# Kernel tuning notes

Measured on AMD Instinct MI355X. Metric: run time of the kernel, lower is better.

## Reference

```python
import math
import jax, jax.numpy as jnp
from jax import lax
import numpy as np

D_MODEL = 1024
BATCH = 16
SEQ = 2048
DEPTH = 2

CTX_LEN = 256
GRID_W = 64
BR_W = D_MODEL
HG_H = 8
HG_DK = BR_W // HG_H
HG_DV = BR_W // HG_H
GDN_H = 8
GDN_DK = BR_W // GDN_H
GDN_DV = BR_W // GDN_H
GDN_QKV = 2 * GDN_H * GDN_DK + GDN_H * GDN_DV
ML_H = 4
ML_DV = BR_W // ML_H
ML_DK = ML_DV // 2
HG_CHUNK = 32
CHUNK = 64
CONV_K = 3
EPS = 1e-6

IN_LAYOUT = (
    ("hg_q", HG_H * HG_DK), ("hg_i", HG_H * HG_DV),
    ("hg_fg_fwd", HG_H * HG_DK), ("hg_fg_bwd", HG_H * HG_DK), ("hg_z", HG_H * HG_DV),
    ("gdn_qkv", GDN_QKV), ("gdn_z", GDN_H * GDN_DV),
    ("gdn_beta_fwd", GDN_H), ("gdn_beta_bwd", GDN_H), ("gdn_a_fwd", GDN_H), ("gdn_a_bwd", GDN_H),
    ("ml_q", ML_H * ML_DK), ("ml_k", ML_H * ML_DK), ("ml_v", ML_H * ML_DV),
    ("ml_o", ML_H * ML_DV), ("ml_z", ML_H * ML_DV),
    ("ml_ig_fwd", ML_H), ("ml_ig_bwd", ML_H), ("ml_fg_fwd", ML_H), ("ml_fg_bwd", ML_H),
    ("gate_0", D_MODEL), ("gate_1", D_MODEL), ("gate_2", D_MODEL),
)
IN_NAMES = tuple(name for name, _ in IN_LAYOUT)
IN_OFFSETS = tuple(int(o) for o in np.cumsum([w for _, w in IN_LAYOUT])[:-1])
IN_DIM = int(sum(w for _, w in IN_LAYOUT))


F32 = jnp.float32


def rmsnorm(x, g):
    xf = x.astype(F32)
    y = xf * lax.rsqrt(jnp.mean(xf * xf, axis=-1, keepdims=True) + EPS)
    return (y * g.astype(F32)).astype(x.dtype)


def l2norm(a):
    return a * lax.rsqrt(jnp.sum(a * a, axis=-1, keepdims=True) + EPS)


def heads(a, n):
    B, T, _ = a.shape
    return a.reshape(B, T, n, -1).transpose(0, 2, 1, 3).astype(F32)


def gates(a):
    return jnp.swapaxes(a, 1, 2).astype(F32)


def head_norm(o, g):
    B, H, T, d = o.shape
    y = rmsnorm(o, g.reshape(H, 1, d))
    return y.transpose(0, 2, 1, 3).reshape(B, T, H * d)


def to_chunks(a, size):
    B, H, T = a.shape[:3]
    return jnp.moveaxis(a.reshape(B, H, T // size, size, *a.shape[3:]), 2, 0)


def from_chunks(a):
    a = jnp.moveaxis(a, 0, 2)
    B, H, n, C = a.shape[:4]
    return a.reshape(B, H, n * C, *a.shape[4:])


def adaln(cvec, w, b):
    m = jax.nn.silu(cvec) @ w + b
    return jnp.split(m, 3, axis=-1)


def conv_grid(a, w, rows):
    B, L, C = a.shape
    y = lax.conv_general_dilated(a.reshape(B, rows, GRID_W, C), w[:, :, None, :].astype(a.dtype),
                                 (1, 1), ((1, 1), (1, 1)),
                                 dimension_numbers=("NHWC", "HWIO", "NHWC"), feature_group_count=C)
    return y.reshape(B, L, C)


def conv_seq(a, w):
    C = a.shape[-1]
    return lax.conv_general_dilated(a, w[1][:, None, :].astype(a.dtype), (1,), ((1, 1),),
                                    dimension_numbers=("NWC", "WIO", "NWC"), feature_group_count=C)


def project(h, w_in, conv_w, rows):
    proj = h @ w_in
    p = dict(zip(IN_NAMES, jnp.split(proj, IN_OFFSETS, axis=-1)))
    qkv = p["gdn_qkv"]
    qkv = conv_grid(qkv, conv_w, rows) if rows is not None else conv_seq(qkv, conv_w)
    p["gdn_qkv"] = jax.nn.silu(qkv)
    return p


def bidir(scan_fn, ctx_fwd, lat_fwd, ctx_bwd, lat_bwd, state0):
    rev = lambda arrs: tuple(jnp.flip(a, axis=2) for a in arrs)
    o_cf, s_f = scan_fn(*ctx_fwd, state0)
    o_lf, _ = scan_fn(*lat_fwd, s_f)
    o_cb, s_b = scan_fn(*rev(ctx_bwd), state0)
    o_lb, _ = scan_fn(*rev(lat_bwd), s_b)
    return o_cf + jnp.flip(o_cb, axis=2), o_lf + jnp.flip(o_lb, axis=2)


def hgrn2_scan(q, k, v, logf, s0):
    causal = jnp.tril(jnp.ones((HG_CHUNK, HG_CHUNK), dtype=bool))[:, :, None]
    b = jnp.cumsum(to_chunks(logf, HG_CHUNK), axis=-2)

    def step(S, xs):
        qc, kc, vc, bc = xs
        o = jnp.einsum('bhtd,bhdv->bhtv', qc * jnp.exp(bc), S)
        dec = jnp.exp(jnp.where(causal, bc[:, :, :, None, :] - bc[:, :, None, :, :], -jnp.inf))
        att = jnp.einsum('bhtd,bhsd,bhtsd->bhts', qc, kc, dec)
        o = o + jnp.einsum('bhts,bhsv->bhtv', att, vc)
        b_end = bc[:, :, -1:, :]
        S = jnp.exp(b_end[:, :, 0, :, None]) * S + jnp.einsum('bhsd,bhsv->bhdv', kc * jnp.exp(b_end - bc), vc)
        return S, o

    S, o = lax.scan(step, s0, (to_chunks(q, HG_CHUNK), to_chunks(k, HG_CHUNK), to_chunks(v, HG_CHUNK), b))
    return from_chunks(o), S


def hgrn2_branch(p_ctx, p_lat, lb, onorm):
    lbh = lb.reshape(HG_H, 1, HG_DK)

    def stream(p):
        q, v = heads(p["hg_q"], HG_H), heads(p["hg_i"], HG_H)
        def direction(d):
            fx = heads(p["hg_fg_" + d], HG_H)
            logf = jnp.logaddexp(jnp.log(lbh), jnp.log1p(-lbh) + jax.nn.log_sigmoid(fx))
            k = (1.0 - lbh) * jax.nn.sigmoid(-fx)
            return (q, k, v, logf)
        return direction("fwd"), direction("bwd")

    (cf, cb), (lf, lbw) = stream(p_ctx), stream(p_lat)
    B = p_ctx["hg_q"].shape[0]
    s0 = jnp.zeros((B, HG_H, HG_DK, HG_DV), F32)
    o_c, o_l = bidir(hgrn2_scan, cf, lf, cb, lbw, s0)
    fin = lambda o, p: (head_norm(o, onorm) * jax.nn.silu(p["hg_z"].astype(F32))).astype(p["hg_z"].dtype)
    return fin(o_c, p_ctx), fin(o_l, p_lat)


def gdn_scan(q, k, v, beta, g, s0):
    q, k, v = to_chunks(q, CHUNK), to_chunks(k, CHUNK), to_chunks(v, CHUNK)
    beta, g = to_chunks(beta, CHUNK), to_chunks(g, CHUNK)
    G = jnp.cumsum(g, axis=-1)
    incl = jnp.tril(jnp.ones((CHUNK, CHUNK), dtype=bool))
    strict = jnp.tril(jnp.ones((CHUNK, CHUNK), dtype=bool), -1)
    L = jnp.exp(jnp.where(incl, G[..., :, None] - G[..., None, :], -jnp.inf))
    kb = k * beta[..., None]
    A = jnp.eye(CHUNK, dtype=F32) + jnp.where(strict, jnp.einsum('...td,...sd->...ts', kb, k) * L, 0.0)
    u = lax.linalg.triangular_solve(A, v * beta[..., None], left_side=True, lower=True, unit_diagonal=True)
    w = lax.linalg.triangular_solve(A, kb * jnp.exp(G)[..., None], left_side=True, lower=True, unit_diagonal=True)
    att = jnp.einsum('...td,...sd->...ts', q, k) * L
    qd = q * jnp.exp(G)[..., None]
    kd = k * jnp.exp(G[..., -1:] - G)[..., None]
    g_end = jnp.exp(G[..., -1])

    def step(S, xs):
        qd_c, kd_c, u_c, w_c, att_c, ge_c = xs
        v_new = u_c - jnp.einsum('bhtd,bhdv->bhtv', w_c, S)
        o = jnp.einsum('bhtd,bhdv->bhtv', qd_c, S) + jnp.einsum('bhts,bhsv->bhtv', att_c, v_new)
        S = ge_c[..., None, None] * S + jnp.einsum('bhsd,bhsv->bhdv', kd_c, v_new)
        return S, o

    S, o = lax.scan(step, s0, (qd, kd, u, w, att, g_end))
    return from_chunks(o), S


def gdn_branch(p_ctx, p_lat, a_log, dt_bias, onorm):
    qk_w = GDN_H * GDN_DK

    def stream(p):
        q, k, v = jnp.split(p["gdn_qkv"], [qk_w, 2 * qk_w], axis=-1)
        q = l2norm(heads(q, GDN_H)) * (GDN_DK ** -0.5)
        k = l2norm(heads(k, GDN_H))
        v = heads(v, GDN_H)
        def direction(d, i):
            beta = jax.nn.sigmoid(gates(p["gdn_beta_" + d]))
            g = -jnp.exp(a_log[i].astype(F32))[:, None] * jax.nn.softplus(
                gates(p["gdn_a_" + d]) + dt_bias[i].astype(F32)[:, None])
            return (q, k, v, beta, g)
        return direction("fwd", 0), direction("bwd", 1)

    (cf, cb), (lf, lbw) = stream(p_ctx), stream(p_lat)
    B = p_ctx["gdn_qkv"].shape[0]
    s0 = jnp.zeros((B, GDN_H, GDN_DK, GDN_DV), F32)
    o_c, o_l = bidir(gdn_scan, cf, lf, cb, lbw, s0)
    fin = lambda o, p: (head_norm(o, onorm) * jax.nn.silu(p["gdn_z"].astype(F32))).astype(p["gdn_z"].dtype)
    return fin(o_c, p_ctx), fin(o_l, p_lat)


def mlstm_scan(q, k, v, ig, lf, state0):
    q, k, v = to_chunks(q, CHUNK), to_chunks(k, CHUNK), to_chunks(v, CHUNK)
    ig, lf = to_chunks(ig, CHUNK), to_chunks(lf, CHUNK)
    incl = jnp.tril(jnp.ones((CHUNK, CHUNK), dtype=bool))
    F = jnp.cumsum(lf, axis=-1)
    D = jnp.where(incl, F[..., :, None] - F[..., None, :] + ig[..., None, :], -jnp.inf)
    D_max = jnp.max(D, axis=-1)
    qk = jnp.einsum('...td,...sd->...ts', q, k)
    F_end = F[..., -1]
    a = F_end[..., None] - F + ig
    a_max = jnp.max(a, axis=-1)

    def step(carry, xs):
        Cs, ns, ms = carry
        q_c, k_c, v_c, F_c, D_c, Dm_c, qk_c, a_c, am_c, Fe_c = xs
        inter = F_c + ms[..., None]
        mt = jnp.maximum(inter, Dm_c)
        wi = jnp.exp(inter - mt)
        P = jnp.exp(D_c - mt[..., None]) * qk_c
        num = wi[..., None] * jnp.einsum('bhtd,bhdv->bhtv', q_c, Cs) + jnp.einsum('bhts,bhsv->bhtv', P, v_c)
        den = wi * jnp.einsum('bhtd,bhd->bht', q_c, ns) + jnp.sum(P, axis=-1)
        h = num / jnp.maximum(jnp.abs(den), jnp.exp(-mt))[..., None]
        m_new = jnp.maximum(Fe_c + ms, am_c)
        ws = jnp.exp(a_c - m_new[..., None])
        dec = jnp.exp(Fe_c + ms - m_new)
        kw = k_c * ws[..., None]
        Cs = dec[..., None, None] * Cs + jnp.einsum('bhsd,bhsv->bhdv', kw, v_c)
        ns = dec[..., None] * ns + jnp.sum(kw, axis=-2)
        return (Cs, ns, m_new), h

    state, h = lax.scan(step, state0, (q, k, v, F, D, D_max, qk, a, a_max, F_end))
    return from_chunks(h), state


def mlstm_branch(p_ctx, p_lat, i_bias, f_bias, onorm):
    def stream(p):
        q = heads(p["ml_q"], ML_H) * (ML_DK ** -0.5)
        k, v = heads(p["ml_k"], ML_H), heads(p["ml_v"], ML_H)
        def direction(d, i):
            ig = gates(p["ml_ig_" + d]) + i_bias[i].astype(F32)[:, None]
            lf = jax.nn.log_sigmoid(gates(p["ml_fg_" + d]) + f_bias[i].astype(F32)[:, None])
            return (q, k, v, ig, lf)
        return direction("fwd", 0), direction("bwd", 1)

    (cf, cb), (lf, lbw) = stream(p_ctx), stream(p_lat)
    B = p_ctx["ml_q"].shape[0]
    s0 = (jnp.zeros((B, ML_H, ML_DK, ML_DV), F32), jnp.zeros((B, ML_H, ML_DK), F32), jnp.zeros((B, ML_H), F32))
    o_c, o_l = bidir(mlstm_scan, cf, lf, cb, lbw, s0)
    fin = lambda o, p: (head_norm(o, onorm) * jax.nn.sigmoid(p["ml_o"].astype(F32))
                        * jax.nn.silu(p["ml_z"].astype(F32))).astype(p["ml_z"].dtype)
    return fin(o_c, p_ctx), fin(o_l, p_lat)


def merge(branches, p, w_br, w_o):
    y = 0.0
# ... rest of the reference not shown
```

## Files before the change

kernel.hip:

```cpp
#include <hip/hip_runtime.h>
#include <hip/hip_bf16.h>
#include <hip/hip_cooperative_groups.h>
#include <cstdio>
namespace cg = cooperative_groups;

#define REP_PRE 1
#define REP_GIN 1
#define REP_SCAN 1
#define REP_MRG 1
#define REP_SYNC 0
#ifndef COOP
#define COOP 1
#endif

typedef unsigned short u16;
using bf16x8 = __attribute__((ext_vector_type(8))) short;
using f32x4 = __attribute__((ext_vector_type(4))) float;

constexpr int D = 1024;
constexpr int NB = 16;
constexpr int SEQ = 2048;
constexpr int CTX = 256;
constexpr int TPB = SEQ + CTX;
constexpr int GB = 4;
// ... 73 lines not shown
      int nn = (tid >> 6) + 4 * i, kk = tid & 63;
      dst[(long)(n0 + nn) * D + k0 + kk] = f2bf(tile[kk][nn]);
    }
    __syncthreads();
  }
}

__device__ void ph_prep_small(const Params& p) {
  int gt = blockIdx.x * blockDim.x + otid(), gs = gridDim.x * blockDim.x;
  for (int i = gt; i < 17 * D + 2 * D; i += gs) {
    if (i < 16 * D) p.silc[i] = siluf_(p.c[i]);
    else if (i < 17 * D) p.silc[i] = siluf_(p.c_ctx[i - 16 * D]);
    else {
      int j = i - 17 * D;
      if (j < D) p.lb[j] = 0.f;
      else { int ch = j - D; p.lb[j] = sigmoidf_(p.hg_lb[D + ch] - p.hg_lb[ch]); }
    }
  }
}

__device__ void ph_mod(const Params& p, char* smem) {
  float (*red)[17][64] = (float (*)[17][64])smem;
  const int tid = otid();
  const int kq = __builtin_amdgcn_readfirstlane(tid >> 6), cc = tid & 63;
  for (int u = blockIdx.x; u < 96; u += gridDim.x) {
    int l = u / 48, col = (u % 48) * 64 + cc;
    float acc[17];
#pragma unroll
    for (int r = 0; r < 17; ++r) acc[r] = 0.f;
    const float* w = p.ada_w + (long)l * D * 3072 + col;
    for (int k = kq * 256; k < kq * 256 + 256; ++k) {
      float wv = w[(long)k * 3072];
#pragma unroll
      for (int r = 0; r < 17; ++r) acc[r] += p.silc[r * D + k] * wv;
    }
#pragma unroll
    for (int r = 0; r < 17; ++r) red[kq][r][cc] = acc[r];
    __syncthreads();
    for (int i = tid; i < 17 * 64; i += 256) {
      int r = i / 64, c2 = i % 64;
      int colo = (u % 48) * 64 + c2;
      float s = red[0][r][c2] + red[1][r][c2] + red[2][r][c2] + red[3][r][c2] + p.ada_b[l * 3072 + colo];
      p.mod[((long)l * 17 + r) * 3072 + colo] = s;
    }
    __syncthreads();
  }
}

__device__ void ph_prenorm(const Params& p, int l, int g) {
  const int tid = otid();
  const int lane = tid & 63;
  const int gw = blockIdx.x * 4 + (tid >> 6), nw = gridDim.x * 4;
  for (int row = gw; row < TG; row += nw) {
    int bl = row / TPB, pp = row % TPB, b = g * GB + bl;
    const float* src; int mrow;
    if (pp < CTX) { src = (l == 0 ? p.ctx : p.ctxs) + ((long)b * CTX + pp) * D; mrow = 16; }
    else { src = (l == 0 ? p.x : p.out) + ((long)b * SEQ + (pp - CTX)) * D; mrow = b; }
    const float* md = p.mod + ((long)l * 17 + mrow) * 3072;
    float4 v[4]; float ss = 0.f;
#pragma unroll
    for (int i = 0; i < 4; ++i) {
      v[i] = ((const float4*)src)[lane + 64 * i];
      ss += v[i].x * v[i].x + v[i].y * v[i].y + v[i].z * v[i].z + v[i].w * v[i].w;
    }
    ss = wave_sum(ss);
    float rs = rsqrtf(ss * (1.f / D) + 1e-6f);
#pragma unroll
    for (int i = 0; i < 4; ++i) {
      int idx = (lane + 64 * i) * 4;
      float4 g4 = *(const float4*)(p.norm_g + l * D + idx);
      float4 sh = *(const float4*)(md + idx);
      float4 sc = *(const float4*)(md + D + idx);
      float h0 = v[i].x * rs * g4.x * (1.f + sc.x) + sh.x;
      float h1 = v[i].y * rs * g4.y * (1.f + sc.y) + sh.y;
      float h2 = v[i].z * rs * g4.z * (1.f + sc.z) + sh.z;
      float h3 = v[i].w * rs * g4.w * (1.f + sc.w) + sh.w;
      uint2 o; o.x = pack2(h0, h1); o.y = pack2(h2, h3);
      *(uint2*)(p.hbuf + (long)row * D + idx) = o;
    }
  }
}

template <int NF>
__device__ __forceinline__ void gemm_kloop(const u16* Ag, long lda, const u16* Bg, long ldb, int K, char* smem, f32x4 (&acc)[4][NF]) {
  const int tid = otid();
  const int wid = tid >> 6, lane = tid & 63, wr = wid >> 1, wc = wid & 1, fr = lane & 15, fq = lane >> 4;
  constexpr int ASZ = 128 * 128;
  constexpr int BSZ = NF * 32 * 128;
  const int lrow = tid >> 3, cs = tid & 7;
  const int cg_ = cs ^ ((lrow >> 1) & 7);
  const u16* Ap = Ag + (long)lrow * lda + cg_ * 8;
  const u16* Bp = Bg + (long)lrow * ldb + cg_ * 8;
  const int nt = K / 64;
#define GK_ISSUE(T, S)                                                                                                   \
  {                                                                                                                      \
    char* _SA = smem + (S) * (ASZ + BSZ); char* _SB = _SA + ASZ;                                                         \
    _Pragma("unroll") for (int _i = 0; _i < 4; ++_i)                                                                     \
      __builtin_amdgcn_global_load_lds((const unsigned*)(Ap + (long)_i * 32 * lda + (T) * 64),                           \
                                       (__attribute__((address_space(3))) unsigned*)(_SA + _i * 4096 + tid * 16), 16, 0, 0); \
    _Pragma("unroll") for (int _i = 0; _i < NF; ++_i)                                                                    \
      __builtin_amdgcn_global_load_lds((const unsigned*)(Bp + (long)_i * 32 * ldb + (T) * 64),                           \
                                       (__attribute__((address_space(3))) unsigned*)(_SB + _i * 4096 + tid * 16), 16, 0, 0); \
  }
  GK_ISSUE(0, 0)
  const int swz = (fr >> 1) & 7;
  for (int t = 0; t < nt; ++t) {
    asm volatile("s_waitcnt vmcnt(0)" ::: "memory");
    __syncthreads();
    if (t + 1 < nt) GK_ISSUE(t + 1, (t + 1) & 1)
    const char* SA = smem + (t & 1) * (ASZ + BSZ); const char* SB = SA + ASZ;
#pragma unroll
    for (int kk = 0; kk < 2; ++kk) {
      bf16x8 At[4], Bl[NF];
      const int co = ((kk * 4 + fq) ^ swz) * 16;
#pragma unroll
      for (int m = 0; m < 4; ++m) At[m] = *(const bf16x8*)(SA + (wr * 64 + m * 16 + fr) * 128 + co);
#pragma unroll
      for (int n = 0; n < NF; ++n) Bl[n] = *(const bf16x8*)(SB + (wc * NF * 16 + n * 16 + fr) * 128 + co);
#pragma unroll
      for (int m = 0; m < 4; ++m)
#pragma unroll
        for (int n = 0; n < NF; ++n) acc[m][n] = __builtin_amdgcn_mfma_f32_16x16x32_bf16(Bl[n], At[m], acc[m][n], 0, 0, 0);
    }
  }
#undef GK_ISSUE
}

__device__ void ph_gemm_in(const Params& p, char* smem) {
  const int tid = otid();
  const int wid = tid >> 6, lane = tid & 63, wr = wid >> 1, wc = wid & 1, fr = lane & 15, fq = lane >> 4;
  for (int t = blockIdx.x; t < 72 * 129; t += gridDim.x) {
    int nt = t / 72, mt = t % 72;
    f32x4 acc[4][4];
#pragma unroll
    for (int m = 0; m < 4; ++m)
#pragma unroll
      for (int n = 0; n < 4; ++n) acc[m][n] = f32x4{0.f, 0.f, 0.f, 0.f};
    gemm_kloop<4>(p.hbuf + (long)mt * 128 * D, D, p.WinT + (long)nt * 128 * D, D, D, smem, acc);
    if (nt < 128) {
      u16* dbase; long dld; int cb;
      if (nt >= 40 && nt < 64) { dbase = p.obuf + (long)TG * 3072; dld = 3072; cb = (nt - 40) * 128; }
      else { dbase = p.proj; dld = PLD; cb = nt * 128; }
#pragma unroll
      for (int m = 0; m < 4; ++m) {
        int row = mt * 128 + wr * 64 + m * 16 + fr;
#pragma unroll
        for (int n = 0; n < 4; ++n) {
          int col = cb + wc * 64 + n * 16 + fq * 4;
          uint2 o; o.x = pack2(acc[m][n][0], acc[m][n][1]); o.y = pack2(acc[m][n][2], acc[m][n][3]);
          *(uint2*)(dbase + (long)row * dld + col) = o;
        }
      }
    } else if (wc == 0) {
#pragma unroll
      for (int m = 0; m < 4; ++m) {
        int row = mt * 128 + wr * 64 + m * 16 + fr;
#pragma unroll
        for (int n = 0; n < 4; ++n) {
          int col = n * 16 + fq * 4;
          *(float4*)(p.gates + (long)row * GLD + col) = float4{acc[m][n][0], acc[m][n][1], acc[m][n][2], acc[m][n][3]};
        }
      }
    }
  }
}

__device__ void ph_conv(const Params& p, int l) {
  const int tid = otid();
  const int lane = tid & 63;
  const int gw = blockIdx.x * 4 + (tid >> 6), nw = gridDim.x * 4;
  const u16* stg = p.obuf + (long)TG * 3072;
  for (int task = gw; task < TG * 8; task += nw) {
    int row = task >> 3, h = task & 7;
    int bl = row / TPB, t = row % TPB;
    int part = lane >> 4, c8 = lane & 15;
    int chn = part * 1024 + h * 128 + c8 * 8;
    float val[8];
#pragma unroll
    for (int e = 0; e < 8; ++e) val[e] = 0.f;
    if (part < 3) {
      const float* cwb = p.gdn_conv + (long)l * 9 * 3072 + chn;
      if (t < CTX) {
#pragma unroll
        for (int jj = 0; jj < 3; ++jj) {
          int tt = t + jj - 1;
          if (tt >= 0 && tt < CTX) {
            uint4 raw = *(const uint4*)(stg + (long)(bl * TPB + tt) * 3072 + chn);
            float xv[8]; unpack8(raw, xv);
            float4 w0 = *(const float4*)(cwb + (3 + jj) * 3072), w1 = *(const float4*)(cwb + (3 + jj) * 3072 + 4);
            val[0] += xv[0] * w0.x; val[1] += xv[1] * w0.y; val[2] += xv[2] * w0.z; val[3] += xv[3] * w0.w;
            val[4] += xv[4] * w1.x; val[5] += xv[5] * w1.y; val[6] += xv[6] * w1.z; val[7] += xv[7] * w1.w;
          }
        }
      } else {
        int lt = t - CTX, rr0 = lt >> 6, cc0 = lt & 63;
#pragma unroll
        for (int ii = 0; ii < 3; ++ii) {
          int rr = rr0 + ii - 1;
          if (rr < 0 || rr >= 32) continue;
#pragma unroll
          for (int jj = 0; jj < 3; ++jj) {
            int cc = cc0 + jj - 1;
            if (cc < 0 || cc >= 64) continue;
            uint4 raw = *(const uint4*)(stg + (long)(bl * TPB + CTX + rr * 64 + cc) * 3072 + chn);
            float xv[8]; unpack8(raw, xv);
            float4 w0 = *(const float4*)(cwb + (ii * 3 + jj) * 3072), w1 = *(const float4*)(cwb + (ii * 3 + jj) * 3072 + 4);
            val[0] += xv[0] * w0.x; val[1] += xv[1] * w0.y; val[2] += xv[2] * w0.z; val[3] += xv[3] * w0.w;
            val[4] += xv[4] * w1.x; val[5] += xv[5] * w1.y; val[6] += xv[6] * w1.z; val[7] += xv[7] * w1.w;
          }
        }
      }
    }
    float ss = 0.f;
#pragma unroll
    for (int e = 0; e < 8; ++e) { val[e] = siluf_(val[e]); ss += val[e] * val[e]; }
    ss += __shfl_xor(ss, 1); ss += __shfl_xor(ss, 2); ss += __shfl_xor(ss, 4); ss += __shfl_xor(ss, 8);
    float scl = 1.f;
    if (part == 0) scl = rsqrtf(ss + 1e-6f) * 0.08838834764831845f;
    else if (part == 1) scl = rsqrtf(ss + 1e-6f);
    if (part < 3) {
      uint4 o;
      o.x = pack2(val[0] * scl, val[1] * scl); o.y = pack2(val[2] * scl, val[3] * scl);
      o.z = pack2(val[4] * scl, val[5] * scl); o.w = pack2(val[6] * scl, val[7] * scl);
      *(uint4*)(p.proj + (long)row * PLD + C_GQ + chn) = o;
    }
  }
}

struct ScanSmem {
  float q[TC][128];
  float k[TC][128];
  float f[TC][128];
  float v[TC][64];
  float sc[TC][4];
};

__device__ __forceinline__ int scan_row(int bl, int dir, int pos) {
  int t;
  if (pos < CTX) t = dir ? (CTX - 1 - pos) : pos;
// ... 587 lines not shown
        for (int ct = 0; ct < 4; ++ct) {
          S[rt][ct] = mfma16(a, ldf(&sm.XT[0][0], 40, ct * 16 + fr, fq * 8), S[rt][ct]);
          st4(&sm.ST[ct * 16 + fr][w * 32 + rt * 16 + fq * 4], S[rt][ct][0], S[rt][ct][1], S[rt][ct][2], S[rt][ct][3]);
        }
      }
      if (mixer == 2) {
        if (tid < 128) {
          float sum = 0.f;
#pragma unroll
          for (int e = 0; e < 32; ++e) sum += bf2f(sm.KDT[tid][e]);
          sm.u.ml.nvec[tid] = dsc * sm.u.ml.nvec[tid] + sum;
        }
        mcar = mnew;
      }
    }
    __syncthreads();
  }
}

#define MMA_MASK 7
__device__ void ph_scan(const Params& p, int l, int g, char* smem) {
  for (int u = blockIdx.x; u < 384; u += gridDim.x) {
    int mixer = u / 128;
#if MMA_MASK == 7
    scan_unit_mma(p, l, g, u, *(CSmem*)smem);
#else
    if ((MMA_MASK >> mixer) & 1) scan_unit_mma(p, l, g, u, *(CSmem*)smem);
    else scan_unit(p, l, g, u, *(ScanSmem*)smem);
#endif
  }
}

__device__ void ph_brfin(const Params& p, int l, int g) {
  const int tid = otid();
  const int lane = tid & 63;
  const int gw = blockIdx.x * 4 + (tid >> 6), nw = gridDim.x * 4;
  for (int wu = gw; wu < TG * 3; wu += nw) {
    int row = wu / 3, mixer = wu % 3;
    int pp = row % TPB;
    if (l == 1 && pp < CTX) continue;
    const u16* of = p.obuf + (long)row * 3072 + mixer * 1024 + lane * 16;
    const u16* ob = p.obuf + ((long)TG + row) * 3072 + mixer * 1024 + lane * 16;
    float o[16], t8[8];
    uint4 a0 = *(const uint4*)of, a1 = *(const uint4*)(of + 8), b0 = *(const uint4*)ob, b1 = *(const uint4*)(ob + 8);
    unpack8(a0, o); unpack8(a1, o + 8);
    unpack8(b0, t8);
#pragma unroll
    for (int e = 0; e < 8; ++e) o[e] += t8[e];
    unpack8(b1, t8);
#pragma unroll
    for (int e = 0; e < 8; ++e) o[8 + e] += t8[e];
    float ss = 0.f;
#pragma unroll
    for (int e = 0; e < 16; ++e) ss += o[e] * o[e];
    ss += __shfl_xor(ss, 1); ss += __shfl_xor(ss, 2); ss += __shfl_xor(ss, 4);
    float hd = 128.f;
    if (mixer == 2) { ss += __shfl_xor(ss, 8); hd = 256.f; }
    float rs = rsqrtf(ss / hd + 1e-6f);
    const float* on = (mixer == 0 ? p.hg_onorm : (mixer == 1 ? p.gdn_onorm : p.ml_onorm)) + l * D + lane * 16;
    int zc = mixer == 0 ? C_HGZ : (mixer == 1 ? C_GZ : C_MZ);
    const u16* zp = p.proj + (long)row * PLD + zc + lane * 16;
    float z[16];
    uint4 z0 = *(const uint4*)zp, z1 = *(const uint4*)(zp + 8);
    unpack8(z0, z); unpack8(z1, z + 8);
    float res[16];
#pragma unroll
    for (int e = 0; e < 16; ++e) res[e] = o[e] * rs * on[e] * siluf_(z[e]);
    if (mixer == 2) {
      const u16* gp = p.proj + (long)row * PLD + C_MO + lane * 16;
      uint4 g0 = *(const uint4*)gp, g1 = *(const uint4*)(gp + 8);
      unpack8(g0, z); unpack8(g1, z + 8);
#pragma unroll
      for (int e = 0; e < 16; ++e) res[e] *= sigmoidf_(z[e]);
    }
    uint4 w0, w1;
    w0.x = pack2(res[0], res[1]); w0.y = pack2(res[2], res[3]); w0.z = pack2(res[4], res[5]); w0.w = pack2(res[6], res[7]);
    w1.x = pack2(res[8], res[9]); w1.y = pack2(res[10], res[11]); w1.z = pack2(res[12], res[13]); w1.w = pack2(res[14], res[15]);
    u16* dst = p.obuf + (long)row * 3072 + mixer * 1024 + lane * 16;
    *(uint4*)dst = w0; *(uint4*)(dst + 8) = w1;
  }
}

__device__ void ph_gemm_merge(const Params& p, int l, char* smem) {
  const int tid = otid();
  const int wid = tid >> 6, lane = tid & 63, wr = wid >> 1, wc = wid & 1, fr = lane & 15, fq = lane >> 4;
  for (int t = blockIdx.x; t < 72 * 16; t += gridDim.x) {
    int nt = t / 72, mt = t % 72;
    if (l == 1 && (mt % 18) < 2) continue;
    f32x4 tot[4][2];
#pragma unroll
    for (int m = 0; m < 4; ++m)
#pragma unroll
      for (int n = 0; n < 2; ++n) tot[m][n] = f32x4{0.f, 0.f, 0.f, 0.f};
    for (int i = 0; i < 3; ++i) {
      f32x4 acc[4][2];
#pragma unroll
      for (int m = 0; m < 4; ++m)
#pragma unroll
        for (int n = 0; n < 2; ++n) acc[m][n] = f32x4{0.f, 0.f, 0.f, 0.f};
      gemm_kloop<2>(p.obuf + (long)mt * 128 * 3072 + i * 1024, 3072, p.WbrT + ((long)i * D + nt * 64) * D, D, D, smem, acc);
#pragma unroll
      for (int m = 0; m < 4; ++m) {
        int row = mt * 128 + wr * 64 + m * 16 + fr;
#pragma unroll
        for (int n = 0; n < 2; ++n) {
          int col = nt * 64 + wc * 32 + n * 16 + fq * 4;
          uint2 gr = *(const uint2*)(p.proj + (long)row * PLD + C_GATE + i * 1024 + col);
          tot[m][n][0] += sigmoidf_(__uint_as_float(gr.x << 16)) * acc[m][n][0];
          tot[m][n][1] += sigmoidf_(__uint_as_float(gr.x & 0xffff0000u)) * acc[m][n][1];
          tot[m][n][2] += sigmoidf_(__uint_as_float(gr.y << 16)) * acc[m][n][2];
          tot[m][n][3] += sigmoidf_(__uint_as_float(gr.y & 0xffff0000u)) * acc[m][n][3];
        }
      }
    }
#pragma unroll
    for (int m = 0; m < 4; ++m) {
      int row = mt * 128 + wr * 64 + m * 16 + fr;
#pragma unroll
      for (int n = 0; n < 2; ++n) {
        int col = nt * 64 + wc * 32 + n * 16 + fq * 4;
        uint2 o; o.x = pack2(tot[m][n][0], tot[m][n][1]); o.y = pack2(tot[m][n][2], tot[m][n][3]);
        *(uint2*)(p.hbuf + (long)row * D + col) = o;
      }
    }
  }
}

__device__ void ph_gemm_out(const Params& p, int l, int g, char* smem) {
  const int tid = otid();
  const int wid = tid >> 6, lane = tid & 63, wr = wid >> 1, wc = wid & 1, fr = lane & 15, fq = lane >> 4;
  for (int t = blockIdx.x; t < 72 * 8; t += gridDim.x) {
    int nt = t / 72, mt = t % 72;
    if (l == 1 && (mt % 18) < 2) continue;
    f32x4 acc[4][4];
#pragma unroll
    for (int m = 0; m < 4; ++m)
#pragma unroll
      for (int n = 0; n < 4; ++n) acc[m][n] = f32x4{0.f, 0.f, 0.f, 0.f};
    gemm_kloop<4>(p.hbuf + (long)mt * 128 * D, D, p.WoT + (long)nt * 128 * D, D, D, smem, acc);
#pragma unroll
    for (int m = 0; m < 4; ++m) {
      int row = mt * 128 + wr * 64 + m * 16 + fr;
      int bl = row / TPB, pp = row % TPB, b = g * GB + bl;
      const float* src; float* dst; int mrow;
      if (pp < CTX) { src = p.ctx + ((long)b * CTX + pp) * D; dst = p.ctxs + ((long)b * CTX + pp) * D; mrow = 16; }
      else { long off = ((long)b * SEQ + (pp - CTX)) * D; src = (l == 0 ? p.x : p.out) + off; dst = p.out + off; mrow = b; }
      const float* gt = p.mod + ((long)l * 17 + mrow) * 3072 + 2048;
#pragma unroll
      for (int n = 0; n < 4; ++n) {
        int col = nt * 128 + wc * 64 + n * 16 + fq * 4;
        float4 xv = *(const float4*)(src + col), gv = *(const float4*)(gt + col);
        float4 o;
        o.x = xv.x + gv.x * acc[m][n][0]; o.y = xv.y + gv.y * acc[m][n][1];
        o.z = xv.z + gv.z * acc[m][n][2]; o.w = xv.w + gv.w * acc[m][n][3];
        *(float4*)(dst + col) = o;
      }
    }
  }
}

__device__ void ph_final(const Params& p) {
  const int tid = otid();
  const int lane = tid & 63;
  const int gw = blockIdx.x * 4 + (tid >> 6), nw = gridDim.x * 4;
  for (int row = gw; row < NB * SEQ; row += nw) {
    float4* src = (float4*)(p.out + (long)row * D);
    float4 v[4]; float ss = 0.f;
#pragma unroll
    for (int i = 0; i < 4; ++i) {
      v[i] = src[lane + 64 * i];
      ss += v[i].x * v[i].x + v[i].y * v[i].y + v[i].z * v[i].z + v[i].w * v[i].w;
    }
    ss = wave_sum(ss);
    float rs = rsqrtf(ss * (1.f / D) + 1e-6f);
#pragma unroll
    for (int i = 0; i < 4; ++i) {
      float4 g4 = ((const float4*)p.final_g)[lane + 64 * i];
      float4 o; o.x = v[i].x * rs * g4.x; o.y = v[i].y * rs * g4.y; o.z = v[i].z * rs * g4.z; o.w = v[i].w * rs * g4.w;
      src[lane + 64 * i] = o;
    }
  }
}


#define XB_TMO      128
#define XB_XCNT(j)  (256  + 64 * (j))
#define XB_XSUB(j)  (1280 + 64 * (j))
#define XB_XGEN(j)  (2304 + 64 * (j))
#define XB_TOP      3328
#define XB_TOPGEN   3392
#define XCD_BAR_WORDS 3456
#define XB_SPIN_CAP (1u << 22)
#define LAS __attribute__((address_space(3)))
__device__ __forceinline__ unsigned xb_ld(unsigned* p) { return __hip_atomic_load(p, __ATOMIC_RELAXED, __HIP_MEMORY_SCOPE_AGENT); }
__device__ __forceinline__ unsigned xb_add(unsigned* p, unsigned v) { return __hip_atomic_fetch_add(p, v, __ATOMIC_RELAXED, __HIP_MEMORY_SCOPE_AGENT); }
__device__ __forceinline__ unsigned xb_xcc_id() { return (unsigned)__builtin_amdgcn_s_getreg((3 << 11) | 20) & 0xFu; }
#define XB_SPIN(cond, bar) do { unsigned _sp = 0; while (cond) { __builtin_amdgcn_s_sleep(1); \
    if ((++_sp & 255u) == 0u) { if (xb_ld(&(bar)[XB_TMO])) break; if (_sp > XB_SPIN_CAP) { atomicAdd(&(bar)[XB_TMO], 1u); break; } } } } while (0)
struct XcdBarrier { unsigned* bar; unsigned x; volatile LAS unsigned* st; };
__device__ __forceinline__ XcdBarrier xcd_barrier_post(unsigned* bar, volatile LAS unsigned* st) {
  XcdBarrier b; b.bar = bar; b.x = xb_xcc_id(); b.st = st;
  if (threadIdx.x == 0) (void)xb_add(&bar[XB_XCNT(b.x)], 1u);
  return b;
}
__device__ __forceinline__ void xcd_barrier_complete(unsigned* bar, unsigned x, unsigned& nloc, unsigned& nx) {
  const unsigned G = gridDim.x * gridDim.y * gridDim.z;
  unsigned sum, cnt, mine, sp = 0u;
  for (;;) {
    sum = 0u; cnt = 0u; mine = 0u;
#pragma unroll
    for (unsigned j = 0; j < 16; ++j) { const unsigned c = xb_ld(&bar[XB_XCNT(j)]); sum += c; cnt += (c > 0u) ? 1u : 0u; mine = (j == x) ? c : mine; }
    if (sum == G) break;
    __builtin_amdgcn_s_sleep(1);
    if ((++sp & 255u) == 0u) { if (xb_ld(&bar[XB_TMO])) break; if (sp > XB_SPIN_CAP) { atomicAdd(&bar[XB_TMO], 1u); break; } }
  }
  nloc = mine > 0u ? mine : 1u; nx = cnt > 0u ? cnt : 1u;
}
__device__ __forceinline__ void xcd_barrier(const XcdBarrier& b) {
  asm volatile("s_waitcnt vmcnt(0)" ::: "memory");
  __syncthreads();
  if (threadIdx.x == 0) {
    unsigned* bar = b.bar;
    __builtin_amdgcn_s_waitcnt(0);
    unsigned nloc = b.st[0], nx = b.st[1];
    if (nloc == 0u) { xcd_barrier_complete(bar, b.x, nloc, nx); b.st[0] = nloc; b.st[1] = nx; }
    const unsigned old = xb_add(&bar[XB_XSUB(b.x)], 1u);
    const unsigned gen = old / nloc;
    if (old + 1u == (gen + 1u) * nloc) {
      __builtin_amdgcn_fence(__ATOMIC_RELEASE, "agent");
      asm volatile("s_waitcnt vmcnt(0)" ::: "memory");
      const unsigned og = xb_add(&bar[XB_TOP], 1u);
      const unsigned tg = og / nx;
      if (og + 1u == (tg + 1u) * nx) xb_add(&bar[XB_TOPGEN], 1u);
      else XB_SPIN(xb_ld(&bar[XB_TOPGEN]) == tg, bar);
      __builtin_amdgcn_fence(__ATOMIC_ACQUIRE, "agent");
      xb_add(&bar[XB_XGEN(b.x)], 1u);
      asm volatile("s_waitcnt vmcnt(0)" ::: "memory");
    } else {
      XB_SPIN(xb_ld(&bar[XB_XGEN(b.x)]) == gen, bar);
      __builtin_amdgcn_fence(__ATOMIC_ACQUIRE, "agent");
      asm volatile("s_waitcnt vmcnt(0)" ::: "memory");
    }
  }
  __syncthreads();
}

constexpr int NSTEPS = 2 + 24 + 1 + 24 + 1;

__device__ void run_step(const Params& p, int step, char* smem) {
  if (step == 0) { ph_convert(p, 0, smem); ph_prep_small(p); return; }
  if (step == 1) { ph_mod(p, smem); return; }
  if (step == 26) { ph_convert(p, 1, smem); return; }
  if (step == NSTEPS - 1) { ph_final(p); return; }
  int l, s;
  if (step < 26) { l = 0; s = step - 2; } else { l = 1; s = step - 27; }
  int g = s / 6, k = s % 6;
  switch (k) {
    case 0: ph_prenorm(p, l, g); break;
    case 1: ph_gemm_in(p, smem); break;
    case 2: ph_scan(p, l, g, smem); break;
    case 3: ph_brfin(p, l, g); break;
    case 4: ph_gemm_merge(p, l, smem); break;
    case 5: ph_gemm_out(p, l, g, smem); break;
  }
}

#if !COOP
__global__ void __launch_bounds__(256, 2) k_step(Params p, int step) {
  __shared__ __attribute__((aligned(16))) char smem[sizeof(CSmem) > sizeof(ScanSmem) ? sizeof(CSmem) : sizeof(ScanSmem)];
  run_step(p, step, smem);
}
#else
__global__ void __launch_bounds__(256, 2) k_mega(Params p) {
  __shared__ __attribute__((aligned(16))) char smem[sizeof(CSmem) > sizeof(ScanSmem) ? sizeof(CSmem) : sizeof(ScanSmem)];
  __shared__ uint4 xb_words;
  cg::grid_group grid = cg::this_grid();
  if (threadIdx.x == 0) xb_words = make_uint4(0u, 0u, 0u, 0u);
  __syncthreads();
  XcdBarrier xb = xcd_barrier_post(p.bar, (volatile LAS unsigned*)&xb_words);
#define GSYNC() xcd_barrier(xb)
  ph_prep_small(p);
#pragma unroll 1
  for (int l = 0; l < 2; ++l) {
    ph_convert(p, l, smem);
    if (l == 0) { grid.sync(); ph_mod(p, smem); }
    GSYNC();
#pragma unroll 1
    for (int g = 0; g < NGRP; ++g) {
      ph_prenorm(p, l, g); GSYNC();
      ph_gemm_in(p, smem); GSYNC();
      ph_conv(p, l); GSYNC();
      ph_scan(p, l, g, smem); GSYNC();
      ph_brfin(p, l, g); GSYNC();
      ph_gemm_merge(p, l, smem); GSYNC();
      ph_gemm_out(p, l, g, smem); GSYNC();
    }
  }
  ph_final(p);
}
#endif

extern "C" void kernel_launch(void* const* d_in, const int* in_sizes, int n_in, void* d_out, int out_size, void* d_ws,
                              size_t ws_size, hipStream_t stream) {
  Params p{};
  p.x = (const float*)d_in[0]; p.c = (const float*)d_in[1]; p.ctx = (const float*)d_in[2]; p.c_ctx = (const float*)d_in[3];
  p.ada_w = (const float*)d_in[4]; p.ada_b = (const float*)d_in[5]; p.norm_g = (const float*)d_in[6]; p.w_in = (const float*)d_in[7];
  p.hg_lb = (const float*)d_in[8]; p.hg_onorm = (const float*)d_in[9]; p.gdn_conv = (const float*)d_in[10];
  p.gdn_a_log = (const float*)d_in[11]; p.gdn_dt_bias = (const float*)d_in[12]; p.gdn_onorm = (const float*)d_in[13];
  p.ml_i_bias = (const float*)d_in[14]; p.ml_f_bias = (const float*)d_in[15]; p.ml_onorm = (const float*)d_in[16];
  p.w_branch = (const float*)d_in[17]; p.w_out = (const float*)d_in[18]; p.final_g = (const float*)d_in[19];
  p.out = (float*)d_out;
  char* ws = (char*)d_ws;
  size_t off = 0;
  auto take = [&](size_t bytes) { char* r = ws + off; off += (bytes + 255) & ~(size_t)255; return r; };
  p.WinT = (u16*)take((size_t)NPAD * D * 2);
  p.WbrT = (u16*)take((size_t)3 * D * D * 2);
  p.WoT = (u16*)take((size_t)D * D * 2);
  p.hbuf = (u16*)take((size_t)TG * D * 2);
  p.proj = (u16*)take((size_t)TG * PLD * 2);
  p.obuf = (u16*)take((size_t)2 * TG * 3072 * 2);
  p.mod = (float*)take((size_t)2 * 17 * 3072 * 4);
  p.lb = (float*)take((size_t)2 * D * 4);
  p.silc = (float*)take((size_t)17 * D * 4);
  p.gates = (float*)take((size_t)TG * GLD * 4);
  p.ctxs = (float*)take((size_t)NB * CTX * D * 4);
  p.bar = (unsigned*)take((size_t)XCD_BAR_WORDS * 4);
  if (off > ws_size) { fprintf(stderr, "workspace too small: need %zu have %zu\n", off, ws_size); return; }

  static int grid_blocks = 0;
  if (!grid_blocks) {
    int dev = 0, cus = 0, per_cu = 0;
    hipGetDevice(&dev);
    hipDeviceGetAttribute(&cus, hipDeviceAttributeMultiprocessorCount, dev);
#if COOP
    hipOccupancyMaxActiveBlocksPerMultiprocessor(&per_cu, k_mega, 256, 0);
#else
    hipOccupancyMaxActiveBlocksPerMultiprocessor(&per_cu, k_step, 256, 0);
#endif
    if (per_cu < 1) per_cu = 1;
    if (per_cu > 2) per_cu = 2;
    grid_blocks = cus * per_cu;
  }
#if COOP
  hipMemsetAsync(p.bar, 0, (size_t)XCD_BAR_WORDS * 4, stream);
  void* args[] = {&p};
  hipError_t e = hipLaunchCooperativeKernel((void*)k_mega, dim3(grid_blocks), dim3(256), args, 0, stream);
  if (e != hipSuccess) fprintf(stderr, "cooperative launch failed: %s (grid %d)\n", hipGetErrorString(e), grid_blocks);
#else
  for (int s = 0; s < NSTEPS; ++s) k_step<<<grid_blocks, 256, 0, stream>>>(p, s);
#endif
}
```

Before: 12.25 ms.

## Use 256-row GEMM tiles with triple-buffered 32-wide K pipeline

Result: faster. 11.79 ms (-3.8%).

```diff
diff --git a/kernel.hip b/kernel.hip
--- a/kernel.hip
+++ b/kernel.hip
@@ -179,68 +179,85 @@
 }
 
 template <int NF>
-__device__ __forceinline__ void gemm_kloop(const u16* Ag, long lda, const u16* Bg, long ldb, int K, char* smem, f32x4 (&acc)[4][NF]) {
+__device__ __forceinline__ void gemm_kloop256(const u16* Ag, long lda, const u16* Bg, long ldb, int K, char* smem, f32x4 (&acc)[8][NF]) {
   const int tid = otid();
   const int wid = tid >> 6, lane = tid & 63, wr = wid >> 1, wc = wid & 1, fr = lane & 15, fq = lane >> 4;
-  constexpr int ASZ = 128 * 128;
-  constexpr int BSZ = NF * 32 * 128;
-  const int lrow = tid >> 3, cs = tid & 7;
-  const int cg_ = cs ^ ((lrow >> 1) & 7);
-  const u16* Ap = Ag + (long)lrow * lda + cg_ * 8;
-  const u16* Bp = Bg + (long)lrow * ldb + cg_ * 8;
-  const int nt = K / 64;
+  constexpr int ASZ = 256 * 64;
+  constexpr int BSZ = NF * 32 * 64;
+  constexpr int SSZ = ASZ + BSZ;
+  constexpr int NLD = 4 + NF / 2;
+  const int lrow = tid >> 2, cs = tid & 3;
+  const int cgl = cs ^ ((lrow >> 2) & 3);
+  const u16* Ap = Ag + (long)lrow * lda + cgl * 8;
+  const u16* Bp = Bg + (long)lrow * ldb + cgl * 8;
+  const int nt = K / 32;
 #define GK_ISSUE(T, S)                                                                                                   \
   {                                                                                                                      \
-    char* _SA = smem + (S) * (ASZ + BSZ); char* _SB = _SA + ASZ;                                                         \
+    char* _SA = smem + (S) * SSZ; char* _SB = _SA + ASZ;                                                                 \
     _Pragma("unroll") for (int _i = 0; _i < 4; ++_i)                                                                     \
-      __builtin_amdgcn_global_load_lds((const unsigned*)(Ap + (long)_i * 32 * lda + (T) * 64),                           \
+      __builtin_amdgcn_global_load_lds((const unsigned*)(Ap + (long)_i * 64 * lda + (T) * 32),                           \
                                        (__attribute__((address_space(3))) unsigned*)(_SA + _i * 4096 + tid * 16), 16, 0, 0); \
-    _Pragma("unroll") for (int _i = 0; _i < NF; ++_i)                                                                    \
-      __builtin_amdgcn_global_load_lds((const unsigned*)(Bp + (long)_i * 32 * ldb + (T) * 64),                           \
+    _Pragma("unroll") for (int _i = 0; _i < NF / 2; ++_i)                                                                \
+      __builtin_amdgcn_global_load_lds((const unsigned*)(Bp + (long)_i * 64 * ldb + (T) * 32),                           \
                                        (__attribute__((address_space(3))) unsigned*)(_SB + _i * 4096 + tid * 16), 16, 0, 0); \
   }
   GK_ISSUE(0, 0)
-  const int swz = (fr >> 1) & 7;
-  for (int t = 0; t < nt; ++t) {
-    asm volatile("s_waitcnt vmcnt(0)" ::: "memory");
-    __syncthreads();
-    if (t + 1 < nt) GK_ISSUE(t + 1, (t + 1) & 1)
-    const char* SA = smem + (t & 1) * (ASZ + BSZ); const char* SB = SA + ASZ;
-#pragma unroll
-    for (int kk = 0; kk < 2; ++kk) {
-      bf16x8 At[4], Bl[NF];
-      const int co = ((kk * 4 + fq) ^ swz) * 16;
-#pragma unroll
-      for (int m = 0; m < 4; ++m) At[m] = *(const bf16x8*)(SA + (wr * 64 + m * 16 + fr) * 128 + co);
-#pragma unroll
-      for (int n = 0; n < NF; ++n) Bl[n] = *(const bf16x8*)(SB + (wc * NF * 16 + n * 16 + fr) * 128 + co);
-#pragma unroll
-      for (int m = 0; m < 4; ++m)
-#pragma unroll
-        for (int n = 0; n < NF; ++n) acc[m][n] = __builtin_amdgcn_mfma_f32_16x16x32_bf16(Bl[n], At[m], acc[m][n], 0, 0, 0);
-    }
-  }
+  GK_ISSUE(1, 1)
+  const int co = (fq ^ ((fr >> 2) & 3)) * 16;
+#define GK_STEP(T, ST, S2, LAST1, LAST2)                                                                                 \
+  {                                                                                                                      \
+    if (!(LAST1)) asm volatile("s_waitcnt vmcnt(%0)" ::"n"(NLD) : "memory");                                             \
+    else asm volatile("s_waitcnt vmcnt(0)" ::: "memory");                                                                \
+    __builtin_amdgcn_s_barrier();                                                                                        \
+    if (!(LAST2)) GK_ISSUE((T) + 2, S2)                                                                                  \
+    bf16x8 At[8], Bl[NF];                                                                                                \
+    _Pragma("unroll") for (int m = 0; m < 8; ++m)                                                                        \
+      asm volatile("ds_read_b128 %0, %1 offset:%2" : "=v"(At[m]) : "v"(aA), "n"((ST) * SSZ + m * 1024));                  \
+    _Pragma("unroll") for (int n = 0; n < NF; ++n)                                                                       \
+      asm volatile("ds_read_b128 %0, %1 offset:%2" : "=v"(Bl[n]) : "v"(aB), "n"((ST) * SSZ + n * 1024));                  \
+    if (NF == 4)                                                                                                         \
+      asm volatile("s_waitcnt lgkmcnt(0)" : "+v"(At[0]), "+v"(At[1]), "+v"(At[2]), "+v"(At[3]), "+v"(At[4]), "+v"(At[5]), \
+                   "+v"(At[6]), "+v"(At[7]), "+v"(Bl[0]), "+v"(Bl[1]), "+v"(Bl[NF - 2]), "+v"(Bl[NF - 1]));              \
+    else                                                                                                                 \
+      asm volatile("s_waitcnt lgkmcnt(0)" : "+v"(At[0]), "+v"(At[1]), "+v"(At[2]), "+v"(At[3]), "+v"(At[4]), "+v"(At[5]), \
+                   "+v"(At[6]), "+v"(At[7]), "+v"(Bl[0]), "+v"(Bl[1]));                                                  \
+    _Pragma("unroll") for (int m = 0; m < 8; ++m)                                                                        \
+      _Pragma("unroll") for (int n = 0; n < NF; ++n)                                                                     \
+        acc[m][n] = __builtin_amdgcn_mfma_f32_16x16x32_bf16(Bl[n], At[m], acc[m][n], 0, 0, 0);                           \
+  }
+  const unsigned lds0 = (unsigned)(unsigned long)(__attribute__((address_space(3))) const char*)smem;
+  const unsigned aA = lds0 + (wr * 128 + fr) * 64 + co;
+  const unsigned aB = lds0 + ASZ + (wc * NF * 16 + fr) * 64 + co;
+  for (int t = 0; t < nt - 2; t += 3) {
+    GK_STEP(t, 0, 2, false, false)
+    GK_STEP(t + 1, 1, 0, false, false)
+    GK_STEP(t + 2, 2, 1, false, false)
+  }
+  GK_STEP(nt - 2, 0, 2, false, true)
+  GK_STEP(nt - 1, 1, 0, true, true)
+#undef GK_STEP
+  __builtin_amdgcn_s_barrier();
 #undef GK_ISSUE
 }
 
 __device__ void ph_gemm_in(const Params& p, char* smem) {
   const int tid = otid();
   const int wid = tid >> 6, lane = tid & 63, wr = wid >> 1, wc = wid & 1, fr = lane & 15, fq = lane >> 4;
-  for (int t = blockIdx.x; t < 72 * 129; t += gridDim.x) {
-    int nt = t / 72, mt = t % 72;
-    f32x4 acc[4][4];
-#pragma unroll
-    for (int m = 0; m < 4; ++m)
+  for (int t = blockIdx.x; t < 36 * 129; t += gridDim.x) {
+    int nt = t / 36, mt = t % 36;
+    f32x4 acc[8][4];
+#pragma unroll
+    for (int m = 0; m < 8; ++m)
 #pragma unroll
       for (int n = 0; n < 4; ++n) acc[m][n] = f32x4{0.f, 0.f, 0.f, 0.f};
-    gemm_kloop<4>(p.hbuf + (long)mt * 128 * D, D, p.WinT + (long)nt * 128 * D, D, D, smem, acc);
+    gemm_kloop256<4>(p.hbuf + (long)mt * 256 * D, D, p.WinT + (long)nt * 128 * D, D, D, smem, acc);
     if (nt < 128) {
       u16* dbase; long dld; int cb;
       if (nt >= 40 && nt < 64) { dbase = p.obuf + (long)TG * 3072; dld = 3072; cb = (nt - 40) * 128; }
       else { dbase = p.proj; dld = PLD; cb = nt * 128; }
 #pragma unroll
-      for (int m = 0; m < 4; ++m) {
-        int row = mt * 128 + wr * 64 + m * 16 + fr;
+      for (int m = 0; m < 8; ++m) {
+        int row = mt * 256 + wr * 128 + m * 16 + fr;
 #pragma unroll
         for (int n = 0; n < 4; ++n) {
           int col = cb + wc * 64 + n * 16 + fq * 4;
@@ -250,8 +267,8 @@
       }
     } else if (wc == 0) {
 #pragma unroll
-      for (int m = 0; m < 4; ++m) {
-        int row = mt * 128 + wr * 64 + m * 16 + fr;
+      for (int m = 0; m < 8; ++m) {
+        int row = mt * 256 + wr * 128 + m * 16 + fr;
 #pragma unroll
         for (int n = 0; n < 4; ++n) {
           int col = n * 16 + fq * 4;
@@ -1005,26 +1022,26 @@
 }
 
 __device__ void ph_gemm_merge(const Params& p, int l, char* smem) {
-  const int tid = otid();
-  const int wid = tid >> 6, lane = tid & 63, wr = wid >> 1, wc = wid & 1, fr = lane & 15, fq = lane >> 4;
-  for (int t = blockIdx.x; t < 72 * 16; t += gridDim.x) {
-    int nt = t / 72, mt = t % 72;
-    if (l == 1 && (mt % 18) < 2) continue;
-    f32x4 tot[4][2];
-#pragma unroll
-    for (int m = 0; m < 4; ++m)
+  for (int t = blockIdx.x; t < 36 * 16; t += gridDim.x) {
+    int nt = t / 36, mt = t % 36;
+    if (l == 1 && (mt % 9) == 0) continue;
+    f32x4 tot[8][2];
+#pragma unroll
+    for (int m = 0; m < 8; ++m)
 #pragma unroll
       for (int n = 0; n < 2; ++n) tot[m][n] = f32x4{0.f, 0.f, 0.f, 0.f};
     for (int i = 0; i < 3; ++i) {
-      f32x4 acc[4][2];
-#pragma unroll
-      for (int m = 0; m < 4; ++m)
+      f32x4 acc[8][2];
+#pragma unroll
+      for (int m = 0; m < 8; ++m)
 #pragma unroll
         for (int n = 0; n < 2; ++n) acc[m][n] = f32x4{0.f, 0.f, 0.f, 0.f};
-      gemm_kloop<2>(p.obuf + (long)mt * 128 * 3072 + i * 1024, 3072, p.WbrT + ((long)i * D + nt * 64) * D, D, D, smem, acc);
-#pragma unroll
-      for (int m = 0; m < 4; ++m) {
-        int row = mt * 128 + wr * 64 + m * 16 + fr;
+      gemm_kloop256<2>(p.obuf + (long)mt * 256 * 3072 + i * 1024, 3072, p.WbrT + ((long)i * D + nt * 64) * D, D, D, smem, acc);
+      const int tid2 = otid();
+      const int wr = (tid2 >> 7) & 1, wc = (tid2 >> 6) & 1, fr = tid2 & 15, fq = (tid2 >> 4) & 3;
+#pragma unroll
+      for (int m = 0; m < 8; ++m) {
+        int row = mt * 256 + wr * 128 + m * 16 + fr;
 #pragma unroll
         for (int n = 0; n < 2; ++n) {
           int col = nt * 64 + wc * 32 + n * 16 + fq * 4;
@@ -1036,9 +1053,11 @@
         }
       }
     }
-#pragma unroll
-    for (int m = 0; m < 4; ++m) {
-      int row = mt * 128 + wr * 64 + m * 16 + fr;
+    const int tid3 = otid();
+    const int wr = (tid3 >> 7) & 1, wc = (tid3 >> 6) & 1, fr = tid3 & 15, fq = (tid3 >> 4) & 3;
+#pragma unroll
+    for (int m = 0; m < 8; ++m) {
+      int row = mt * 256 + wr * 128 + m * 16 + fr;
 #pragma unroll
       for (int n = 0; n < 2; ++n) {
         int col = nt * 64 + wc * 32 + n * 16 + fq * 4;
@@ -1052,26 +1071,26 @@
 __device__ void ph_gemm_out(const Params& p, int l, int g, char* smem) {
   const int tid = otid();
   const int wid = tid >> 6, lane = tid & 63, wr = wid >> 1, wc = wid & 1, fr = lane & 15, fq = lane >> 4;
-  for (int t = blockIdx.x; t < 72 * 8; t += gridDim.x) {
-    int nt = t / 72, mt = t % 72;
-    if (l == 1 && (mt % 18) < 2) continue;
-    f32x4 acc[4][4];
-#pragma unroll
-    for (int m = 0; m < 4; ++m)
-#pragma unroll
-      for (int n = 0; n < 4; ++n) acc[m][n] = f32x4{0.f, 0.f, 0.f, 0.f};
-    gemm_kloop<4>(p.hbuf + (long)mt * 128 * D, D, p.WoT + (long)nt * 128 * D, D, D, smem, acc);
-#pragma unroll
-    for (int m = 0; m < 4; ++m) {
-      int row = mt * 128 + wr * 64 + m * 16 + fr;
+  for (int t = blockIdx.x; t < 36 * 16; t += gridDim.x) {
+    int nt = t / 36, mt = t % 36;
+    if (l == 1 && (mt % 9) == 0) continue;
+    f32x4 acc[8][2];
+#pragma unroll
+    for (int m = 0; m < 8; ++m)
+#pragma unroll
+      for (int n = 0; n < 2; ++n) acc[m][n] = f32x4{0.f, 0.f, 0.f, 0.f};
+    gemm_kloop256<2>(p.hbuf + (long)mt * 256 * D, D, p.WoT + (long)nt * 64 * D, D, D, smem, acc);
+#pragma unroll
+    for (int m = 0; m < 8; ++m) {
+      int row = mt * 256 + wr * 128 + m * 16 + fr;
       int bl = row / TPB, pp = row % TPB, b = g * GB + bl;
       const float* src; float* dst; int mrow;
       if (pp < CTX) { src = p.ctx + ((long)b * CTX + pp) * D; dst = p.ctxs + ((long)b * CTX + pp) * D; mrow = 16; }
       else { long off = ((long)b * SEQ + (pp - CTX)) * D; src = (l == 0 ? p.x : p.out) + off; dst = p.out + off; mrow = b; }
       const float* gt = p.mod + ((long)l * 17 + mrow) * 3072 + 2048;
 #pragma unroll
-      for (int n = 0; n < 4; ++n) {
-        int col = nt * 128 + wc * 64 + n * 16 + fq * 4;
+      for (int n = 0; n < 2; ++n) {
+        int col = nt * 64 + wc * 32 + n * 16 + fq * 4;
         float4 xv = *(const float4*)(src + col), gv = *(const float4*)(gt + col);
         float4 o;
         o.x = xv.x + gv.x * acc[m][n][0]; o.y = xv.y + gv.y * acc[m][n][1];
@@ -1190,12 +1209,12 @@
 
 #if !COOP
 __global__ void __launch_bounds__(256, 2) k_step(Params p, int step) {
-  __shared__ __attribute__((aligned(16))) char smem[sizeof(CSmem) > sizeof(ScanSmem) ? sizeof(CSmem) : sizeof(ScanSmem)];
+  __shared__ __attribute__((aligned(16))) char smem[73728];
   run_step(p, step, smem);
 }
 #else
 __global__ void __launch_bounds__(256, 2) k_mega(Params p) {
-  __shared__ __attribute__((aligned(16))) char smem[sizeof(CSmem) > sizeof(ScanSmem) ? sizeof(CSmem) : sizeof(ScanSmem)];
+  __shared__ __attribute__((aligned(16))) char smem[73728];
   __shared__ uint4 xb_words;
   cg::grid_group grid = cg::this_grid();
   if (threadIdx.x == 0) xb_words = make_uint4(0u, 0u, 0u, 0u);
```
